# Performance work log

Hardware: AMD Instinct MI355X
Metric: run time of the kernel (lower is better)

## Reference

```python
import math
import jax, jax.numpy as jnp
from jax import lax
import numpy as np

D_MODEL = 2048
BATCH = 8
SEQ = 2048
DEPTH = 2

GRID_W = 64
CTX_LEN = 256
HEAD_DIM = 128
ATT_HEADS = 6
ATT_KV_HEADS = 2
RET_HEADS = 4
RET_DK = 128
RET_DV = 128
SSD_HEADS = 12
SSD_HEAD_DIM = 64
SSD_GROUPS = 2
SSD_STATE = 128
SSD_CONV = 5
ATT_W = ATT_HEADS * HEAD_DIM
KV_W = ATT_KV_HEADS * HEAD_DIM
RET_QK_W = RET_HEADS * RET_DK
RET_W = RET_HEADS * RET_DV
SSD_W = SSD_HEADS * SSD_HEAD_DIM
SSD_BC = SSD_GROUPS * SSD_STATE
CONV_CH = SSD_W + 2 * SSD_BC
D_MIX = ATT_W + RET_W + SSD_W
IN_WIDTHS = (ATT_W, KV_W, KV_W, RET_QK_W, RET_QK_W, RET_W, RET_W, SSD_W, CONV_CH, SSD_HEADS, SSD_HEADS)
D_IN = sum(IN_WIDTHS)
D_FF = -(-8 * D_MODEL // (3 * 256)) * 256
CHUNK = 128
Q_BLOCK = 128
ROPE_THETA = 10000.0
EPS = 1e-6


def rmsnorm(x, g=None):
    xf = x.astype(jnp.float32)
    y = xf * lax.rsqrt(jnp.mean(xf * xf, axis=-1, keepdims=True) + EPS)
    if g is not None:
        y = y * g.astype(jnp.float32)
    return y.astype(x.dtype)


def axial_rope(rows):
    row = jnp.repeat(jnp.arange(rows, dtype=jnp.float32), GRID_W)
    col = jnp.tile(jnp.arange(GRID_W, dtype=jnp.float32), rows)
    n_freq = HEAD_DIM // 4
    inv = ROPE_THETA ** (-jnp.arange(n_freq, dtype=jnp.float32) / n_freq)
    ang = jnp.concatenate([row[:, None] * inv, col[:, None] * inv], axis=-1)
    return jnp.cos(ang), jnp.sin(ang)


def apply_rope(x, cos, sin):
    xf = x.astype(jnp.float32).reshape(*x.shape[:-1], -1, 2)
    x1, x2 = xf[..., 0], xf[..., 1]
    cs, sn = cos[None, :, None, :], sin[None, :, None, :]
    out = jnp.stack([x1 * cs - x2 * sn, x1 * sn + x2 * cs], axis=-1).reshape(x.shape)
    return out.astype(x.dtype)


def dwconv_centred(u, w, b):
    k = w.shape[0]
    out = lax.conv_general_dilated(u, w[:, None, :].astype(u.dtype), window_strides=(1,),
                                   padding=[(k // 2, k // 2)], dimension_numbers=('NWC', 'WIO', 'NWC'),
                                   feature_group_count=u.shape[-1])
    return out + b


def chunked_scan(q, k, v, log_a, s0):
    bsz, L, H, N = q.shape
    P = v.shape[-1]
    nc = L // CHUNK
    f32 = jnp.float32
    qc = q.reshape(bsz, nc, CHUNK, H, N).astype(f32)
    kc = k.reshape(bsz, nc, CHUNK, H, N).astype(f32)
    vc = v.reshape(bsz, nc, CHUNK, H, P).astype(f32)
    acs = jnp.cumsum(log_a.astype(f32).reshape(bsz, nc, CHUNK, H), axis=2)
    tri = jnp.tril(jnp.ones((CHUNK, CHUNK), dtype=bool))
    seg = acs[:, :, :, None, :] - acs[:, :, None, :, :]
    dmat = jnp.exp(jnp.where(tri[None, None, :, :, None], seg, -jnp.inf))
    scores = jnp.einsum('bcihn,bcjhn->bcijh', qc, kc) * dmat
    y_intra = jnp.einsum('bcijh,bcjhp->bcihp', scores, vc)
    decay_end = jnp.exp(acs[:, :, -1:, :] - acs)
    states = jnp.einsum('bcjhn,bcjh,bcjhp->cbhnp', kc, decay_end, vc)
    chunk_decay = jnp.exp(acs[:, :, -1, :]).transpose(1, 0, 2)

    def step(s, inp):
        st, dec = inp
        return s * dec[..., None, None] + st, s

    s_final, s_enter = lax.scan(step, s0.astype(f32), (states, chunk_decay))
    y_inter = jnp.einsum('bcihn,cbhnp,bcih->bcihp', qc, s_enter, jnp.exp(acs))
    return (y_intra + y_inter).reshape(bsz, L, H, P).astype(v.dtype), s_final


def bidir_scan(q, k_f, k_b, v, la_f, la_b, s0_f, s0_b):
    y_f, s_f = chunked_scan(q, k_f, v, la_f, s0_f)
    fl = lambda t: jnp.flip(t, axis=1)
    y_b, s_b = chunked_scan(fl(q), fl(k_b), fl(v), fl(la_b), s0_b)
    return y_f + fl(y_b), s_f, s_b


def block_attention(q, k, v):
    bsz, L, hq, dh = q.shape
    rep = hq // ATT_KV_HEADS
    nb = L // Q_BLOCK
    qb = q.reshape(bsz, nb, Q_BLOCK, ATT_KV_HEADS, rep, dh).transpose(1, 0, 2, 3, 4, 5)
    scale = HEAD_DIM ** -0.5

    def one_block(qi):
        s = jnp.einsum('bqgrd,bkgd->bgrqk', qi, k).astype(jnp.float32) * scale
        pr = jax.nn.softmax(s, axis=-1).astype(v.dtype)
        return jnp.einsum('bgrqk,bkgd->bqgrd', pr, v)

    out = lax.map(one_block, qb)
    return out.transpose(1, 0, 2, 3, 4, 5).reshape(bsz, L, hq * dh)


def token_tensors(h, p, rope):
    bsz, L, _ = h.shape
    splits = [int(s) for s in np.cumsum(IN_WIDTHS)[:-1]]
    aq, ak, av, rq, rk, rv, rg, z, xbc, dtf, dtb = jnp.split(h @ p['w_in'], splits, axis=-1)
    aq = rmsnorm(aq.reshape(bsz, L, ATT_HEADS, HEAD_DIM), p['q_norm_g'])
    ak = rmsnorm(ak.reshape(bsz, L, ATT_KV_HEADS, HEAD_DIM), p['k_norm_g'])
    av = av.reshape(bsz, L, ATT_KV_HEADS, HEAD_DIM)
    rq = rq.reshape(bsz, L, RET_HEADS, RET_DK)
    rk = rk.reshape(bsz, L, RET_HEADS, RET_DK) * (RET_DK ** -0.5)
    rv = rv.reshape(bsz, L, RET_HEADS, RET_DV)
    if rope is not None:
        cos, sin = rope
        aq, ak, rq, rk = (apply_rope(t, cos, sin) for t in (aq, ak, rq, rk))
    xbc = jax.nn.silu(dwconv_centred(xbc, p['conv_w'], p['conv_b']))
    xs, bs, cs = jnp.split(xbc, [SSD_W, SSD_W + SSD_BC], axis=-1)
    hpg = SSD_HEADS // SSD_GROUPS
    xs = xs.reshape(bsz, L, SSD_HEADS, SSD_HEAD_DIM)
    bs = jnp.repeat(bs.reshape(bsz, L, SSD_GROUPS, SSD_STATE), hpg, axis=2)
    cs = jnp.repeat(cs.reshape(bsz, L, SSD_GROUPS, SSD_STATE), hpg, axis=2)
    dt_f = jax.nn.softplus(dtf.astype(jnp.float32) + p['dt_bias_f'].astype(jnp.float32))
    dt_b = jax.nn.softplus(dtb.astype(jnp.float32) + p['dt_bias_b'].astype(jnp.float32))
    la_f = dt_f * -jnp.exp(p['a_log_f'].astype(jnp.float32))
    la_b = dt_b * -jnp.exp(p['a_log_b'].astype(jnp.float32))
    ret_lf = jnp.broadcast_to(jnp.log1p(-jnp.exp2(p['ret_decay_f'].astype(jnp.float32))), (bsz, L, RET_HEADS))
    ret_lb = jnp.broadcast_to(jnp.log1p(-jnp.exp2(p['ret_decay_b'].astype(jnp.float32))), (bsz, L, RET_HEADS))
    return dict(aq=aq, ak=ak, av=av, rq=rq, rk=rk, rv=rv, rg=rg, ret_lf=ret_lf, ret_lb=ret_lb,
                z=z, xs=xs, cs=cs, k_f=bs * dt_f[..., None].astype(bs.dtype),
                k_b=bs * dt_b[..., None].astype(bs.dtype), la_f=la_f, la_b=la_b)


def mixer_output(att, ret, ssd, t, p):
    bsz, L = att.shape[:2]
    ret = rmsnorm(ret).reshape(bsz, L, RET_W) * jax.nn.silu(t['rg'])
    ssd = (ssd + p['d_skip'][:, None] * t['xs']).reshape(bsz, L, SSD_W)
    ssd = rmsnorm(ssd * jax.nn.silu(t['z']), p['ssd_norm_g'])
    return jnp.concatenate([att, ret, ssd], axis=-1) @ p['w_out']


def swiglu(h, p):
    return (jax.nn.silu(h @ p['w_gate']) * (h @ p['w_up'])) @ p['w_down']


def hybrid_layer(x, xc, c, c_ctx, p, rope, last):
    bsz = x.shape[0]
    mod = jax.nn.silu(c) @ p['w_mod'] + p['b_mod']
    mod_c = jax.nn.silu(c_ctx) @ p['w_mod'] + p['b_mod']
    sh1, sc1, g1, sh2, sc2, g2 = [m[:, None, :] for m in jnp.split(mod, 6, axis=-1)]
    shc1, scc1, gc1, shc2, scc2, gc2 = jnp.split(mod_c, 6, axis=-1)

    h = rmsnorm(x, p['pre_mix_g']) * (1 + sc1) + sh1
    hc = rmsnorm(xc, p['pre_mix_g']) * (1 + scc1) + shc1
    t = token_tensors(h, p, rope)
    tc = token_tensors(hc, p, None)

    zr = jnp.zeros((bsz, RET_HEADS, RET_DK, RET_DV), jnp.float32)
    zs = jnp.zeros((bsz, SSD_HEADS, SSD_STATE, SSD_HEAD_DIM), jnp.float32)
    ret_c, rs_f, rs_b = bidir_scan(tc['rq'], tc['rk'], tc['rk'], tc['rv'], tc['ret_lf'], tc['ret_lb'], zr, zr)
    ssd_c, ss_f, ss_b = bidir_scan(tc['cs'], tc['k_f'], tc['k_b'], tc['xs'], tc['la_f'], tc['la_b'], zs, zs)

    k_all = jnp.concatenate([tc['ak'], t['ak']], axis=1)
    v_all = jnp.concatenate([tc['av'], t['av']], axis=1)
    att = block_attention(t['aq'], k_all, v_all)
    ret, _, _ = bidir_scan(t['rq'], t['rk'], t['rk'], t['rv'], t['ret_lf'], t['ret_lb'], rs_f, rs_b)
    ssd, _, _ = bidir_scan(t['cs'], t['k_f'], t['k_b'], t['xs'], t['la_f'], t['la_b'], ss_f, ss_b)
    m = mixer_output(att, ret, ssd, t, p)
    x = x + g1 * rmsnorm(m, p['post_mix_g'])
    f = swiglu(rmsnorm(x, p['pre_ffn_g']) * (1 + sc2) + sh2, p)
    x = x + g2 * rmsnorm(f, p['post_ffn_g'])

    if not last:
        att_c = block_attention(tc['aq'], tc['ak'], tc['av'])
        mc = mixer_output(att_c, ret_c, ssd_c, tc, p)
        xc = xc + gc1 * rmsnorm(mc, p['post_mix_g'])
        fc = swiglu(rmsnorm(xc, p['pre_ffn_g']) * (1 + scc2) + shc2, p)
        xc = xc + gc2 * rmsnorm(fc, p['post_ffn_g'])
    return x, xc


def setup_inputs(seed: int = 0) -> dict:
    key = jax.random.key(seed)
    ks = jax.random.split(key, 32)
    f32 = jnp.float32
    nrm = lambda k, shape, s: jax.random.normal(k, shape, f32) * s
    L = DEPTH
    lo, hi = math.log(1e-3), math.log(1e-1)
    dt_f = jnp.exp(jax.random.uniform(ks[17], (L, SSD_HEADS), f32) * (hi - lo) + lo)
    dt_b = jnp.exp(jax.random.uniform(ks[18], (L, SSD_HEADS), f32) * (hi - lo) + lo)
    base_decay = -5.0 - jnp.arange(RET_HEADS, dtype=f32)
    return {
        "x": nrm(ks[0], (BATCH, SEQ, D_MODEL), 1.0),
        "c": nrm(ks[1], (BATCH, D_MODEL), 1.0),
        "ctx": nrm(ks[2], (BATCH, CTX_LEN, D_MODEL), 1.0),
        "c_ctx": nrm(ks[3], (D_MODEL,), 1.0),
        "w_mod": nrm(ks[4], (L, D_MODEL, 6 * D_MODEL), 0.5 * D_MODEL ** -0.5),
        "b_mod": nrm(ks[5], (L, 6 * D_MODEL), 0.02),
        "pre_mix_g": 1.0 + nrm(ks[6], (L, D_MODEL), 0.02),
        "post_mix_g": 1.0 + nrm(ks[7], (L, D_MODEL), 0.02),
        "pre_ffn_g": 1.0 + nrm(ks[8], (L, D_MODEL), 0.02),
        "post_ffn_g": 1.0 + nrm(ks[9], (L, D_MODEL), 0.02),
        "w_in": nrm(ks[10], (L, D_MODEL, D_IN), D_MODEL ** -0.5),
        "q_norm_g": 1.0 + nrm(ks[11], (L, HEAD_DIM), 0.02),
        "k_norm_g": 1.0 + nrm(ks[12], (L, HEAD_DIM), 0.02),
        "ret_decay_f": base_decay + nrm(ks[13], (L, RET_HEADS), 0.1),
        "ret_decay_b": base_decay + nrm(ks[14], (L, RET_HEADS), 0.1),
        "conv_w": nrm(ks[15], (L, SSD_CONV, CONV_CH), SSD_CONV ** -0.5),
        "conv_b": nrm(ks[16], (L, CONV_CH), 0.02),
        "dt_bias_f": dt_f + jnp.log(-jnp.expm1(-dt_f)),
        "dt_bias_b": dt_b + jnp.log(-jnp.expm1(-dt_b)),
        "a_log_f": jnp.log(jax.random.uniform(ks[19], (L, SSD_HEADS), f32, 1.0, 16.0)),
        "a_log_b": jnp.log(jax.random.uniform(ks[20], (L, SSD_HEADS), f32, 1.0, 16.0)),
        "d_skip": 1.0 + nrm(ks[21], (L, SSD_HEADS), 0.02),
# ... rest of the reference not shown
```

## Files before the change

kernel.hip:

```cpp
#define TAILCUT 49152
#include <hip/hip_runtime.h>
#include <hip/hip_cooperative_groups.h>
#include <cstdio>
#include <cstdint>
namespace cg = cooperative_groups;
__device__ __forceinline__ int otid() { int t = threadIdx.x; asm volatile("" : "+v"(t)); return t; }
namespace pg8 {
#define PG8_LAS __attribute__((address_space(3)))
typedef unsigned short bf16_t;
typedef short bf16x8 __attribute__((ext_vector_type(8)));
typedef float f32x4 __attribute__((ext_vector_type(4)));
typedef unsigned u32x4 __attribute__((ext_vector_type(4)));
constexpr int BM = 256, BK = 64, HALF = 128, HTB = HALF * BK * 2  , STAGE_BYTES = 8 * HTB, NXCD = 8, WGM = 8;

__host__ __device__ __forceinline__ int lds_byte(int r, int c) { const int st = (r >> 4) * 2 + (c >> 5), rr = r & 15, cc = c & 31, ob = rr * 64 + cc * 2; return st * 1024 + (ob ^ (((ob >> 9) & 1) << 5)); }
__host__ __device__ __forceinline__ void stage_rc(int b, int& R, int& C) { const int st = b / 1024, sb = b % 1024, swz = sb ^ (((sb >> 9) & 1) << 5); R = (st >> 1) * 16 + swz / 64; C = (st & 1) * 32 + (swz % 64) / 2; }
__host__ __device__ __forceinline__ int perm32(int rho) { const int n = rho >> 4, i = rho & 15; return 8 * (i >> 2) + 4 * n + (i & 3); }

struct Unit { int pm, pn; };
struct Gemm { const bf16_t* A; const bf16_t* Bt; int M, N, K; };

struct StaticOrder {
    int nM, nN, nwg, G, c;
    __host__ __device__ void init(int M, int N, int G_, int c_) { nM = M / BM; nN = N / BM; nwg = nM * nN; G = G_; c = c_; }
    __host__ __device__ bool next(int i, Unit& u) const {
        const long L = (long)i * G + c; if (L >= nwg) return false;
        int wgid = (int)L; { const int q = nwg / NXCD, r = nwg % NXCD, xcd = wgid % NXCD, off = wgid / NXCD; wgid = (xcd < r ? xcd * (q + 1) : r * (q + 1) + (xcd - r) * q) + off; }
        const int nig = WGM * nN, gid = wgid / nig, fm = gid * WGM, gsz = (nM - fm) < WGM ? (nM - fm) : WGM;
        u.pm = fm + ((wgid % nig) % gsz); u.pn = (wgid % nig) / gsz; return true;
    }
    __device__ __forceinline__ void a_ready(const Unit&) const {}
    __device__ __forceinline__ void done(const Unit&) const {}
};

__device__ __forceinline__ unsigned cvt_pk_bf16(float lo, float hi) { unsigned r; asm volatile("v_cvt_pk_bf16_f32 %0, %1, %2" : "=v"(r) : "v"(lo), "v"(hi)); return r; }
typedef float f32x2 __attribute__((ext_vector_type(2)));
__device__ __forceinline__ float silu_f(float x) { return x * __builtin_amdgcn_rcpf(1.0f + __builtin_amdgcn_exp2f(-1.4426950408889634f * x)); }
struct EpiStore {
    static constexpr bool PERM = true, AFTER_DRAIN = false;
    bf16_t* O; int ldc; float* dt; int dt_pn;
    __device__ __forceinline__ void operator()(const f32x4 (&acc)[2][2][4][2], const Unit& u, int wr, int wc, int fr, int fq) const {
        const int row0 = u.pm * BM + wr * 64 + fr; const int col0 = u.pn * BM + wc * 32 + 8 * fq;
#pragma unroll
        for (int ai = 0; ai < 2; ++ai)
#pragma unroll
            for (int m = 0; m < 4; ++m) { bf16_t* rowp = O + (size_t)(row0 + ai * HALF + m * 16) * ldc + col0;
#pragma unroll
                for (int bj = 0; bj < 2; ++bj) { const f32x4 v0 = acc[ai][bj][m][0], v1 = acc[ai][bj][m][1];
                    u32x4 w; w.x = cvt_pk_bf16(v0[0], v0[1]); w.y = cvt_pk_bf16(v0[2], v0[3]); w.z = cvt_pk_bf16(v1[0], v1[1]); w.w = cvt_pk_bf16(v1[2], v1[3]);
                    *(u32x4*)(rowp + bj * HALF) = w; } }
        if (dt != nullptr && u.pn == dt_pn && wc == 0 && fq < 3) {
#pragma unroll
            for (int ai = 0; ai < 2; ++ai)
#pragma unroll
                for (int m = 0; m < 4; ++m) { float* d = dt + (size_t)(row0 + ai * HALF + m * 16) * 24 + 8 * fq;
                    *(f32x4*)d = acc[ai][0][m][0]; *(f32x4*)(d + 4) = acc[ai][0][m][1]; }
        }
    }
};
struct EpiSwiglu {
    static constexpr bool PERM = true, AFTER_DRAIN = false;
    bf16_t* O; int ldc;
    __device__ __forceinline__ void operator()(const f32x4 (&acc)[2][2][4][2], const Unit& u, int wr, int wc, int fr, int fq) const {
        const int row0 = u.pm * BM + wr * 64 + fr; const int col0 = u.pn * HALF + wc * 32 + 8 * fq;
#pragma unroll
        for (int ai = 0; ai < 2; ++ai)
#pragma unroll
            for (int m = 0; m < 4; ++m) { bf16_t* rowp = O + (size_t)(row0 + ai * HALF + m * 16) * ldc + col0;
                const f32x4 g0 = acc[ai][0][m][0], g1 = acc[ai][0][m][1], u0 = acc[ai][1][m][0], u1 = acc[ai][1][m][1];
                u32x4 w; w.x = cvt_pk_bf16(silu_f(g0[0]) * u0[0], silu_f(g0[1]) * u0[1]); w.y = cvt_pk_bf16(silu_f(g0[2]) * u0[2], silu_f(g0[3]) * u0[3]);
                w.z = cvt_pk_bf16(silu_f(g1[0]) * u1[0], silu_f(g1[1]) * u1[1]); w.w = cvt_pk_bf16(silu_f(g1[2]) * u1[2], silu_f(g1[3]) * u1[3]);
                *(u32x4*)rowp = w; }
    }
};
struct InprojOrder {
    StaticOrder base; int G, c, skip;
    __device__ void init(int G_, int c_, int skip_) { base.init(16384, 5632, G_, c_); G = G_; c = c_; skip = skip_; }
    __device__ bool next(int i, Unit& u) const {
        if (base.next(i, u)) return true;
        const int j = i * G + c - base.nwg, nextra = skip ? 96 : 176;
        if (j >= nextra) return false;
        const int jj = j >> 3; u.pm = 64 + (j & 7); u.pn = skip ? (jj < 2 ? 3 + jj : (jj < 6 ? 5 + jj : 10 + jj)) : jj; return true;
    }
// ... 762 lines not shown
        __builtin_amdgcn_s_waitcnt(0);
        unsigned nloc = b.st[0], nx = b.st[1];
        if (nloc == 0u) { xcd_barrier_complete(bar, b.x, nloc, nx); b.st[0] = nloc; b.st[1] = nx; }
        const unsigned old = xb_add(&bar[XB_XSUB(b.x)], 1u);
        const unsigned gen = old / nloc;
        if (old + 1u == (gen + 1u) * nloc) {
            __builtin_amdgcn_fence(__ATOMIC_RELEASE, "agent");
            asm volatile("s_waitcnt vmcnt(0)" ::: "memory");
            const unsigned og = xb_add(&bar[XB_TOP], 1u);
            const unsigned tg = og / nx;
            if (og + 1u == (tg + 1u) * nx) xb_add(&bar[XB_TOPGEN], 1u);
            else XB_SPIN(xb_ld(&bar[XB_TOPGEN]) == tg, bar);
            __builtin_amdgcn_fence(__ATOMIC_ACQUIRE, "agent");
            xb_add(&bar[XB_XGEN(b.x)], 1u);
            asm volatile("s_waitcnt vmcnt(0)" ::: "memory");
        } else {
            XB_SPIN(xb_ld(&bar[XB_XGEN(b.x)]) == gen, bar);
            __builtin_amdgcn_fence(__ATOMIC_ACQUIRE, "agent");
            asm volatile("s_waitcnt vmcnt(0)" ::: "memory");
        }
    }
    __syncthreads();
}

#ifndef TAILCUT
#define TAILCUT 5632
#endif
#ifndef MK_PER_PHASE
#define MK_PER_PHASE 0
#endif
constexpr int NPHASE = 3 + 2 * 9;
__global__ void __launch_bounds__(512, 2) hybrid_fwd(KArgs a) {
    extern __shared__ __attribute__((aligned(16))) unsigned char lds[];
    cg::grid_group grid = cg::this_grid();
    volatile LAS unsigned* bst = (volatile LAS unsigned*)((LAS unsigned char*)lds + LDS_BYTES - 64);
    if (threadIdx.x < 2) bst[threadIdx.x] = 0u;
    __syncthreads();
    XcdBarrier xbar = xcd_barrier_post((unsigned*)(a.ws + WS_BAR), bst);
    const int G = gridDim.x, NGW = G * 8; const long GT = (long)G * 512;
#define PH_VARS() const int tid = otid(), lane = tid & 63, wid = __builtin_amdgcn_readfirstlane(tid >> 6), gw = blockIdx.x * 8 + wid; const long gtid = (long)blockIdx.x * 512 + tid; (void)lane; (void)gw; (void)gtid; \
    int zq = 0; asm volatile("" : "+s"(zq)); unsigned char* ws = (unsigned char*)(__attribute__((address_space(1))) unsigned char*)a.ws + zq; \
    float* ROPE = (float*)(ws + WS_ROPE); float* MOD = (float*)(ws + WS_MOD); float* MODP = (float*)(ws + WS_MODP); \
    bf16_t* WIN_T = (bf16_t*)(ws + WS_WIN); bf16_t* WOUT_T = (bf16_t*)(ws + WS_WOUT); bf16_t* WGU_T = (bf16_t*)(ws + WS_WGU); bf16_t* WD_T = (bf16_t*)(ws + WS_WD); \
    bf16_t* ACT = (bf16_t*)(ws + WS_ACT); bf16_t* PROJ = (bf16_t*)(ws + WS_PROJ); bf16_t* CV = (bf16_t*)(ws + WS_CV); bf16_t* MF = (bf16_t*)(ws + WS_MF); \
    float* XC = (float*)(ws + WS_XC); float* MASK = (float*)(ws + WS_MASK); float* DT = (float*)(ws + WS_DT); bf16_t* XB = (bf16_t*)(ws + WS_XB); (void)XB; float* OUTP = (float*)((__attribute__((address_space(1))) float*)a.out + zq); \
    (void)ROPE; (void)MOD; (void)MODP; (void)WIN_T; (void)WOUT_T; (void)WGU_T; (void)WD_T; (void)ACT; (void)PROJ; (void)CV; (void)MF; (void)XC; (void)MASK; (void)DT; (void)OUTP;
#define INP(i) ((const float*)(__attribute__((address_space(1))) const float*)a.in[(i) + zq])
    int phase = 0; bool dup_l0 = false; (void)dup_l0;
#ifndef PHMASK
#define PHMASK 0xFFF
#endif
#ifndef ATTN_BODY
#define ATTN_BODY attn_body3
#endif
#ifndef LIN_BODY
#define LIN_BODY lin_body3
#endif
#ifndef MIXMASK
#define MIXMASK 7
#endif
#ifndef MIXDUP
#define MIXDUP 0
#endif
#define MIX_DUP(n) (((MIXDUP) >> (n)) & 1)
#define MIX_EN(n) (((MIXMASK) >> (n)) & 1)
#ifndef DUPMASK
#define DUPMASK 0
#endif
#ifndef DUP0MASK
#define DUP0MASK 0
#endif
#define PH_DUP(n) ((((DUPMASK) >> (n)) & 1) + ((((DUP0MASK) >> (n)) & 1) && dup_l0))
#define PH_EN(n) (((PHMASK) >> (n)) & 1)
#define IN_PH() (a.ph_lo <= phase && phase < a.ph_hi)
#define END_PH() do { if (a.ph_lo <= phase && phase + 1 < a.ph_hi) { if (a.ph_lo < 0) grid.sync(); else { XcdBarrier xb2_ = xbar; asm volatile("" : "+s"(xb2_.bar), "+s"(xb2_.x)); xcd_barrier(xb2_); } } ++phase; } while (0)

#define CONVERT_ITEMS(lo_, hi_, w0_, nw_) do { float* scr_ = (float*)lds + wid * 4096; \
    for (int it_ = (lo_) + (w0_); it_ < (hi_); it_ += (nw_)) { const int cl_ = it_ / 24576; int r_ = it_ - cl_ * 24576; \
        if (r_ < 5632) { transpose_item(INP(I_WIN) + (size_t)cl_ * DM * DIN, DM, DIN, 176, WIN_T + (size_t)cl_ * DINP * DM, 0, scr_, r_, lane); continue; } r_ -= 5632; \
        if (r_ < 2048) { transpose_item(INP(I_WOUT) + (size_t)cl_ * DM * DM, DM, DM, 64, WOUT_T + (size_t)cl_ * DM * DM, 0, scr_, r_, lane); continue; } r_ -= 2048; \
        if (r_ < 5632) { transpose_item(INP(I_WGATE) + (size_t)cl_ * DM * DFF, DM, DFF, 176, WGU_T + (size_t)cl_ * 2 * DFF * DM, 1, scr_, r_, lane); continue; } r_ -= 5632; \
        if (r_ < 5632) { transpose_item(INP(I_WUP) + (size_t)cl_ * DM * DFF, DM, DFF, 176, WGU_T + (size_t)cl_ * 2 * DFF * DM, 2, scr_, r_, lane); continue; } r_ -= 5632; \
        transpose_item(INP(I_WDOWN) + (size_t)cl_ * DFF * DM, DFF, DM, 64, WD_T + (size_t)cl_ * DM * DFF, 0, scr_, r_, lane); } } while (0)
    if (PH_EN(0) && IN_PH()) for (int rep_ = 0; rep_ < 1 + PH_DUP(0); ++rep_) { if (rep_) __syncthreads(); PH_VARS();
        CONVERT_ITEMS(0, 5632, gw, NGW); CONVERT_ITEMS(TAILCUT, 49152, gw, NGW);
        __syncthreads();
        float* sl = (float*)lds;
        for (int it = blockIdx.x; it < 2 * 16 * 24; it += G) {
            const int l = it / 384, r2 = it - l * 384, kc = r2 / 24, cb = r2 - kc * 24;
            for (int i = tid; i < 9 * 128; i += 512) { const int r = i >> 7, k = i & 127; const float cv = r < 8 ? INP(I_C)[r * DM + kc * 128 + k] : INP(I_CCTX)[kc * 128 + k]; sl[i] = silu_acc(cv); }
            __syncthreads();
            const int n = cb * 512 + tid; const float* wp = INP(I_WMOD) + ((size_t)l * DM + kc * 128) * 12288 + n;
            float acc[9];
#pragma unroll
            for (int r = 0; r < 9; ++r) acc[r] = 0.f;
            for (int k0 = 0; k0 < 128; k0 += 16) { float wv[16];
#pragma unroll
                for (int k = 0; k < 16; ++k) wv[k] = __builtin_nontemporal_load(wp + (size_t)(k0 + k) * 12288);
#pragma unroll
                for (int k = 0; k < 16; ++k) {
#pragma unroll
                    for (int r = 0; r < 9; ++r) acc[r] += sl[r * 128 + k0 + k] * wv[k]; } }
#pragma unroll
            for (int r = 0; r < 9; ++r) MODP[((size_t)(kc * 2 + l) * 9 + r) * 12288 + n] = acc[r];
            __syncthreads();
        }
        for (long i = gtid; i < 2048; i += GT) { const int pos = (int)i >> 5, f = (int)i & 31; const float inv = powf(10000.f, -(float)f * (1.f / 32.f)); const float ang = (float)pos * inv;
            ROPE[2 * i] = cosf(ang); ROPE[2 * i + 1] = sinf(ang); }
    }
    END_PH();
    if (PH_EN(1) && IN_PH()) for (int rep_ = 0; rep_ < 1 + PH_DUP(1); ++rep_) { if (rep_) __syncthreads(); PH_VARS();
        for (long i = gtid; i < 2 * 9 * 12288; i += GT) { const int l = (int)(i / (9 * 12288)), rem = (int)(i - (long)l * 9 * 12288), r = rem / 12288, n = rem - r * 12288;
            float s = INP(I_BMOD)[l * 12288 + n];
#pragma unroll
            for (int kc = 0; kc < 16; ++kc) s += MODP[((size_t)(kc * 2 + l) * 9 + r) * 12288 + n];
            const int ch_ = n >> 11, k_ = n & 2047;
            if (ch_ == 1) s = (1.0f + s) * INP(I_PREMIX)[l * DM + k_]; else if (ch_ == 2) s = s * INP(I_POSTMIX)[l * DM + k_];
            else if (ch_ == 4) s = (1.0f + s) * INP(I_PREFFN)[l * DM + k_]; else if (ch_ == 5) s = s * INP(I_POSTFFN)[l * DM + k_];
            MOD[i] = s; }
    }
    END_PH();
#ifdef EXTRA_SYNCS
    for (int es_ = 0; es_ < EXTRA_SYNCS; ++es_) xcd_barrier(xbar);
#endif
    if (PH_EN(2) && IN_PH()) for (int rep_ = 0; rep_ < 1 + PH_DUP(2); ++rep_) { if (rep_) __syncthreads(); PH_VARS();
        for (int row = gw; row < MTOT; row += NGW) {
            const float* xin = row < MLAT ? INP(I_X) + (size_t)row * DM : INP(I_CTX) + (size_t)(row - MLAT) * DM;
            row_op<false, false>(xin, nullptr, nullptr, nullptr, nullptr, nullptr, mod_vec(MOD, 0, row, 1), mod_vec(MOD, 0, row, 0), ACT + (size_t)row * DM, lane);
        }
    }
    END_PH();

    for (int l_it = 0; l_it < 2; ++l_it) {
        int l = l_it; asm volatile("" : "+s"(l));
        const int Mcur = (l == 1) ? MLAT : MTOT; dup_l0 = (l == 0);
        if (PH_EN(3) && IN_PH()) for (int rep_ = 0; rep_ < 1 + PH_DUP(3); ++rep_) { if (rep_) __syncthreads(); PH_VARS();
            pg8::Gemm g{ACT, WIN_T + (size_t)l * DINP * DM, MTOT, DINP, DM}; pg8::InprojOrder S; S.init(G, (int)blockIdx.x, l);
            pg8::EpiStore E{PROJ, DINP, DT, C_DT / 256};
            pg8::gemm_phase<pg8::EpiStore, pg8::InprojOrder, true, true>((PG8_LAS unsigned char*)lds, g, S, E);
            if (l == 0) {
                const int nb_ = (1584 - 6 * G > 0 && 1584 - 6 * G < G) ? 1584 - 6 * G : 0;
                if (TAILCUT > 5632 && (int)blockIdx.x >= nb_) CONVERT_ITEMS(5632, (TAILCUT < 18944 ? TAILCUT : 18944), ((int)blockIdx.x - nb_) * 8 + wid, (G - nb_) * 8);
            }
        }
        END_PH();
        if (PH_EN(4) && IN_PH()) for (int rep_ = 0; rep_ < 1 + PH_DUP(4); ++rep_) { if (rep_) __syncthreads(); PH_VARS();
            const float* qg = INP(I_QG) + l * 128; const float* kg = INP(I_KG) + l * 128;
            if (rep_ == 0) for (int row = gw; row < MTOT; row += 3 * NGW) {
                if (row + 2 * NGW < MTOT) { const int rows[3] = {row, row + NGW, row + 2 * NGW}; prep_rows<3>(PROJ, rows, ROPE, qg, kg, lane); }
                else { for (int r2 = row; r2 < MTOT; r2 += NGW) { const int rows[1] = {r2}; prep_rows<1>(PROJ, rows, ROPE, qg, kg, lane); } } }
            const float* cw = INP(I_CONVW) + (size_t)l * 5 * CVW; const float* cbias = INP(I_CONVB) + (size_t)l * CVW;
            for (int u = gw; u < (MTOT / 32) * 10; u += NGW) {
                const int rc = u / 10, cgp = u - rc * 10, r0 = rc * 32, ch = cgp * 128 + 2 * lane;
                int S0, S1; if (r0 < MLAT) { S0 = r0 & ~(SEQ - 1); S1 = S0 + SEQ; } else { S0 = MLAT + ((r0 - MLAT) & ~(CTXL - 1)); S1 = S0 + CTXL; }
                float w0[5], w1[5];
#pragma unroll
                for (int k = 0; k < 5; ++k) { w0[k] = cw[k * CVW + ch]; w1[k] = cw[k * CVW + ch + 1]; }
                const float b0 = cbias[ch], b1 = cbias[ch + 1];
                unsigned uw[36];
#pragma unroll
                for (int i = 0; i < 36; ++i) uw[i] = ld_u(PROJ, r0 - 2 + i, S0, S1, ch);
#pragma unroll
                for (int i = 0; i < 32; ++i) { const int row = r0 + i;
                    const float y0 = b0 + w0[0] * bflo(uw[i]) + w0[1] * bflo(uw[i + 1]) + w0[2] * bflo(uw[i + 2]) + w0[3] * bflo(uw[i + 3]) + w0[4] * bflo(uw[i + 4]);
                    const float y1 = b1 + w1[0] * bfhi(uw[i]) + w1[1] * bfhi(uw[i + 1]) + w1[2] * bfhi(uw[i + 2]) + w1[3] * bfhi(uw[i + 3]) + w1[4] * bfhi(uw[i + 4]);
                    *(unsigned*)(CV + (size_t)row * CVW + ch) = pkbf(pg8::silu_f(y0), pg8::silu_f(y1)); }
            }
            for (int u = gw; u < NBATCH * 24; u += NGW) {
                const int b = u / 24, rem = u - b * 24, dir = rem / 12, h = rem - dir * 12;
                const float bias = INP(dir ? I_DTBB : I_DTBF)[l * 12 + h]; const float A = expf(INP(dir ? I_ALB : I_ALF)[l * 12 + h]);
                float* mq = MASK + ((size_t)(b * 16 + h) * 4 + 2 * dir) * NKEY; float* mkk = mq + NKEY;
                float la[36], ldt[36];
                RSBAR();
#pragma unroll
                for (int i = 0; i < 36; ++i) { const int p = i * 64 + lane; int n = p; if (dir) { const int bp = 2303 - p; n = bp < SEQ ? CTXL + bp : bp - SEQ; }
                    const int row = n < CTXL ? MLAT + b * CTXL + n : b * SEQ + n - CTXL; la[i] = DT[(size_t)row * 24 + dir * 12 + h]; }
                RSBAR();
#pragma unroll
                for (int i = 0; i < 36; ++i) { const float dt = softplus_hw(la[i] + bias); la[i] = -dt * A; ldt[i] = __builtin_amdgcn_logf(dt); }
                float carry = 0.f;
#pragma unroll
                for (int i = 0; i < 36; ++i) { float inc = la[i];
#pragma unroll
                    for (int o = 1; o < 64; o <<= 1) { const float v = __shfl_up(inc, o); if (lane >= o) inc += v; }
                    const float run = carry + inc; carry += __shfl(inc, 63);
                    const int p = i * 64 + lane; int n = p; if (dir) { const int bp = 2303 - p; n = bp < SEQ ? CTXL + bp : bp - SEQ; }
                    mq[n] = run * LOG2E; mkk[n] = run * LOG2E - ldt[i]; }
            }
            for (long i = gtid; i < (long)NBATCH * 4 * NKEY; i += GT) { const int b = (int)(i / (4 * NKEY)), rem = (int)(i - (long)b * 4 * NKEY), h = rem / NKEY, n = rem - h * NKEY;
                const float lf = log1pf(-exp2f(INP(I_RDF)[l * 4 + h])), lb = log1pf(-exp2f(INP(I_RDB)[l * 4 + h]));
                const float vf = lf * (float)n * LOG2E, vb = lb * (float)(n < CTXL ? CTXL - n : 2560 - n) * LOG2E;
                float* m = MASK + ((size_t)(b * 16 + 12 + h) * 4) * NKEY; m[n] = vf; m[NKEY + n] = vf; m[2 * NKEY + n] = vb; m[3 * NKEY + n] = vb; }
        }
        END_PH();
        if (PH_EN(5) && IN_PH()) for (int rep_ = 0; rep_ < 1 + PH_DUP(5); ++rep_) { if (rep_) __syncthreads(); PH_VARS();
            const int NU = 1024 + (l == 0 ? 128 : 0);
            const int vcu = (G % 8 == 0) ? ((int)blockIdx.x % 8) * (G / 8) + (int)blockIdx.x / 8 : (int)blockIdx.x;
            for (int mrep_ = 0; mrep_ < 1 + MIX_DUP(0); ++mrep_) if (MIX_EN(0)) for (int u = vcu; u < NU; u += G) {
                int b, job, qrow0, ctx_row0, lat_row0, NT, qn0, tq0; bool latq;
                if (u < 1024) { const int r = u >> 8, k = u & 255, qblk = k & 7, kb = k >> 3; b = kb & 7; job = r * 4 + (kb >> 3); qrow0 = b * SEQ + qblk * 256; NT = 36; latq = true; qn0 = CTXL + qblk * 256; tq0 = qblk * 256; }
                else { const int uu = u - 1024; b = uu & 7; job = uu >> 3; qrow0 = MLAT + b * CTXL; NT = 4; latq = false; qn0 = 0; tq0 = 0; }
                ctx_row0 = MLAT + b * CTXL; lat_row0 = b * SEQ;
// ... 14 lines not shown
                const int tid_u = otid(), lane_u = tid_u & 63, wid = __builtin_amdgcn_readfirstlane(tid_u >> 6), hi = lane_u >> 5, r32 = lane_u & 31; (void)hi; (void)r32; (void)wid;
                    const int h = job - 6; mx::f32x16 o[4];
                    mx::LIN_BODY<1>(PROJ + (size_t)qrow0 * DINP + C_RQ + h * 128, PROJ + C_RK + h * 128, PROJ + C_RV + h * 128, DINP, ctx_row0, lat_row0, NT,
                                    MASK + ((size_t)(b * 16 + 12 + h) * 4) * NKEY, qn0, tq0, latq, o, (char*)lds);
                    float ss[16];
#pragma unroll
                    for (int r = 0; r < 16; ++r) { float s = 0.f;
#pragma unroll
                        for (int d0 = 0; d0 < 4; ++d0) s += o[d0][r] * o[d0][r];
#pragma unroll
                        for (int of = 1; of < 32; of <<= 1) s += __shfl_xor(s, of);
                        ss[r] = rsqrtf(s * (1.f / 128.f) + EPSN); }
                    unsigned short gv[16][4];
                    mx::SBAR_();
#pragma unroll
                    for (int r = 0; r < 16; ++r) { const size_t row = (size_t)qrow0 + wid * 32 + mx::crow(r, hi);
#pragma unroll
                        for (int d0 = 0; d0 < 4; ++d0) gv[r][d0] = __builtin_nontemporal_load(PROJ + row * DINP + C_RG + h * 128 + 32 * d0 + r32); }
                    mx::SBAR_();
#pragma unroll
                    for (int r = 0; r < 16; ++r) { const size_t row = (size_t)qrow0 + wid * 32 + mx::crow(r, hi);
#pragma unroll
                        for (int d0 = 0; d0 < 4; ++d0) ACT[row * DM + 768 + h * 128 + 32 * d0 + r32] = mx::f2bf(o[d0][r] * ss[r] * pg8::silu_f(mx::bf2f(gv[r][d0]))); }
            }
            for (int mrep_ = 0; mrep_ < 1 + MIX_DUP(2); ++mrep_) if (MIX_EN(2)) for (int u = vcu; u < NU; u += G) {
                int b, job, qrow0, ctx_row0, lat_row0, NT, qn0, tq0; bool latq;
                if (u < 1024) { const int r = u >> 8, k = u & 255, qblk = k & 7, kb = k >> 3; b = kb & 7; job = r * 4 + (kb >> 3); qrow0 = b * SEQ + qblk * 256; NT = 36; latq = true; qn0 = CTXL + qblk * 256; tq0 = qblk * 256; }
                else { const int uu = u - 1024; b = uu & 7; job = uu >> 3; qrow0 = MLAT + b * CTXL; NT = 4; latq = false; qn0 = 0; tq0 = 0; }
                ctx_row0 = MLAT + b * CTXL; lat_row0 = b * SEQ;
                if (job < 10) continue;
                __syncthreads();
                const int tid_u = otid(), lane_u = tid_u & 63, wid = __builtin_amdgcn_readfirstlane(tid_u >> 6), hi = lane_u >> 5, r32 = lane_u & 31; (void)hi; (void)r32; (void)wid;
                    const int p = job - 10, g = p / 3; mx::f32x16 o[4];
                    mx::LIN_BODY<2>(CV + (size_t)qrow0 * CVW + 1024 + g * 128, CV + 768 + g * 128, CV + p * 128, CVW, ctx_row0, lat_row0, NT,
                                    MASK + ((size_t)(b * 16 + 2 * p) * 4) * NKEY, qn0, tq0, latq, o, (char*)lds);
                    const float ds0 = INP(I_DSKIP)[l * 12 + 2 * p], ds1 = INP(I_DSKIP)[l * 12 + 2 * p + 1];
                    unsigned short xv[16][4], zv[16][4];
                    mx::SBAR_();
#pragma unroll
                    for (int r = 0; r < 16; ++r) { const size_t row = (size_t)qrow0 + wid * 32 + mx::crow(r, hi);
#pragma unroll
                        for (int d0 = 0; d0 < 4; ++d0) { xv[r][d0] = CV[row * CVW + p * 128 + 32 * d0 + r32]; zv[r][d0] = __builtin_nontemporal_load(PROJ + row * DINP + C_Z + p * 128 + 32 * d0 + r32); } }
                    mx::SBAR_();
#pragma unroll
                    for (int r = 0; r < 16; ++r) { const size_t row = (size_t)qrow0 + wid * 32 + mx::crow(r, hi);
#pragma unroll
                        for (int d0 = 0; d0 < 4; ++d0) ACT[row * DM + 1280 + p * 128 + 32 * d0 + r32] = mx::f2bf((o[d0][r] + (d0 < 2 ? ds0 : ds1) * mx::bf2f(xv[r][d0])) * pg8::silu_f(mx::bf2f(zv[r][d0]))); }
            }
        }
        END_PH();
        if (PH_EN(6) && IN_PH()) for (int rep_ = 0; rep_ < 1 + PH_DUP(6); ++rep_) { if (rep_) __syncthreads(); PH_VARS();
            const float* sg = INP(I_SSDG) + (size_t)l * 768;
            f32x4 gv[3];
#pragma unroll
            for (int j = 0; j < 3; ++j) gv[j] = *(const f32x4*)(sg + j * 256 + lane * 4);
            for (int row0 = gw; row0 < Mcur; row0 += 3 * NGW) {
                u32x2 w[3][3];
                RSBAR();
#pragma unroll
                for (int q = 0; q < 3; ++q) { const int row = row0 + q * NGW;
#pragma unroll
                    for (int j = 0; j < 3; ++j) w[q][j] = (row < Mcur) ? *(const u32x2*)(ACT + (size_t)row * DM + 1280 + j * 256 + lane * 4) : (u32x2){0u, 0u}; }
                RSBAR();
#pragma unroll
                for (int q = 0; q < 3; ++q) { const int row = row0 + q * NGW; f32x4 v[3]; float ss = 0.f;
#pragma unroll
                    for (int j = 0; j < 3; ++j) { v[j] = (f32x4){bflo(w[q][j].x), bfhi(w[q][j].x), bflo(w[q][j].y), bfhi(w[q][j].y)};
                        ss += (v[j].x * v[j].x + v[j].y * v[j].y) + (v[j].z * v[j].z + v[j].w * v[j].w); }
                    const float rstd = rsqrtf(wave_sum(ss) * (1.f / 768.f) + EPSN);
                    if (row < Mcur) {
#pragma unroll
                        for (int j = 0; j < 3; ++j) { const f32x4 y = (v[j] * rstd) * gv[j]; u32x2 o; o.x = pkbf(y.x, y.y); o.y = pkbf(y.z, y.w);
                            *(u32x2*)(ACT + (size_t)row * DM + 1280 + j * 256 + lane * 4) = o; } } }
            }
        }
        END_PH();
        if (PH_EN(7) && IN_PH()) for (int rep_ = 0; rep_ < 1 + PH_DUP(7); ++rep_) { if (rep_) __syncthreads(); PH_VARS();
            pg8::Gemm g{ACT, WOUT_T + (size_t)l * DM * DM, Mcur, DM, DM}; pg8::StaticOrder S; S.init(Mcur, DM, G, (int)blockIdx.x);
            pg8::EpiStore E{MF, DM, nullptr, -1};
            pg8::gemm_phase<pg8::EpiStore, pg8::StaticOrder, true, true>((PG8_LAS unsigned char*)lds, g, S, E);
            if (l == 0) {
                const int nb_ = (576 - 2 * G > 0 && 576 - 2 * G < G) ? 576 - 2 * G : 0;
                if (TAILCUT > 18944 && (int)blockIdx.x >= nb_) CONVERT_ITEMS(18944, (TAILCUT < 24576 ? TAILCUT : 24576), ((int)blockIdx.x - nb_) * 8 + wid, (G - nb_) * 8);
            }
        }
        END_PH();
        if (PH_EN(8) && IN_PH()) for (int rep_ = 0; rep_ < 1 + PH_DUP(8); ++rep_) { if (rep_) __syncthreads(); PH_VARS();
            for (int row = gw; row < Mcur; row += NGW) {
                bf16_t* xb = XB + (size_t)row * DM;
                if (l == 0) { const float* xin = row < MLAT ? INP(I_X) + (size_t)row * DM : INP(I_CTX) + (size_t)(row - MLAT) * DM;
                    row_op<false, true>(xin, nullptr, MF + (size_t)row * DM, mod_vec(MOD, l, row, 2), nullptr, xb,
                                        mod_vec(MOD, l, row, 4), mod_vec(MOD, l, row, 3), ACT + (size_t)row * DM, lane); }
                else row_op<true, true>(nullptr, xb, MF + (size_t)row * DM, mod_vec(MOD, l, row, 2), nullptr, xb,
                                        mod_vec(MOD, l, row, 4), mod_vec(MOD, l, row, 3), ACT + (size_t)row * DM, lane);
            }
        }
        END_PH();
        if (PH_EN(9) && IN_PH()) for (int rep_ = 0; rep_ < 1 + PH_DUP(9); ++rep_) { if (rep_) __syncthreads(); PH_VARS();
            pg8::Gemm g{ACT, WGU_T + (size_t)l * 2 * DFF * DM, Mcur, 2 * DFF, DM}; pg8::StaticOrder S; S.init(Mcur, 2 * DFF, G, (int)blockIdx.x);
            pg8::EpiSwiglu E{PROJ, DFF};
            pg8::gemm_phase<pg8::EpiSwiglu, pg8::StaticOrder, true, true>((PG8_LAS unsigned char*)lds, g, S, E);
        }
        END_PH();
        if (PH_EN(10) && IN_PH()) for (int rep_ = 0; rep_ < 1 + PH_DUP(10); ++rep_) { if (rep_) __syncthreads(); PH_VARS();
            pg8::Gemm g{PROJ, WD_T + (size_t)l * DM * DFF, Mcur, DM, DFF}; pg8::StaticOrder S; S.init(Mcur, DM, G, (int)blockIdx.x);
            pg8::EpiStore E{MF, DM, nullptr, -1};
            pg8::gemm_phase<pg8::EpiStore, pg8::StaticOrder, true, true>((PG8_LAS unsigned char*)lds, g, S, E);
            if (l == 0) {
                const int nb_ = (576 - 2 * G > 0 && 576 - 2 * G < G) ? 576 - 2 * G : 0;
                if (TAILCUT > 24576 && (int)blockIdx.x >= nb_) CONVERT_ITEMS(24576, TAILCUT, ((int)blockIdx.x - nb_) * 8 + wid, (G - nb_) * 8);
            }
        }
        END_PH();
        if (PH_EN(11) && IN_PH()) for (int rep_ = 0; rep_ < 1 + PH_DUP(11); ++rep_) { if (rep_) __syncthreads(); PH_VARS();
            for (int row = gw; row < Mcur; row += NGW) {
                bf16_t* xb = XB + (size_t)row * DM;
                if (l == 0) row_op<true, true>(nullptr, xb, MF + (size_t)row * DM, mod_vec(MOD, l, row, 5), nullptr, xb,
                                               mod_vec(MOD, 1, row, 1), mod_vec(MOD, 1, row, 0), ACT + (size_t)row * DM, lane);
                else row_op<true, false>(nullptr, xb, MF + (size_t)row * DM, mod_vec(MOD, l, row, 5), OUTP + (size_t)row * DM, nullptr,
                                         nullptr, nullptr, nullptr, lane);
            }
        }
        END_PH();
    }
#undef IN_PH
#undef END_PH
}

extern "C" void kernel_launch(void* const* d_in, const int* in_sizes, int n_in, void* d_out, int out_size, void* d_ws, size_t ws_size, hipStream_t stream) {
    static int grid = 0;
    if (grid == 0) {
        if (n_in != N_IN || out_size != MLAT * DM || ws_size < WS_END) { fprintf(stderr, "kernel_launch: unexpected shapes: n_in %d out %d ws %zu (need %zu)\n", n_in, out_size, ws_size, (size_t)WS_END); grid = -1; return; }
        int dev = 0, cus = 0, per_cu = 0;
        if (hipGetDevice(&dev) != hipSuccess || hipDeviceGetAttribute(&cus, hipDeviceAttributeMultiprocessorCount, dev) != hipSuccess) { grid = -1; return; }
        if (hipFuncSetAttribute((const void*)hybrid_fwd, hipFuncAttributeMaxDynamicSharedMemorySize, LDS_BYTES) != hipSuccess) { fprintf(stderr, "kernel_launch: hipFuncSetAttribute failed\n"); grid = -1; return; }
        if (hipOccupancyMaxActiveBlocksPerMultiprocessor(&per_cu, (const void*)hybrid_fwd, 512, LDS_BYTES) != hipSuccess || per_cu < 1) { fprintf(stderr, "kernel_launch: occupancy query gave %d\n", per_cu); per_cu = 1; }
        (void)hipGetLastError();
        grid = cus * 1;
        fprintf(stderr, "kernel_launch: grid %d (cus %d, per_cu %d), ws %zu\n", grid, cus, per_cu, ws_size);
    }
    if (grid < 0) return;
    if (hipMemsetAsync((char*)d_ws + WS_BAR, 0, XCD_BAR_WORDS * 4, stream) != hipSuccess) { fprintf(stderr, "kernel_launch: memset failed\n"); return; }
    KArgs a{};
    for (int i = 0; i < N_IN; ++i) a.in[i] = (const float*)d_in[i];
    a.out = (float*)d_out; a.ws = (unsigned char*)d_ws;
#if MK_PER_PHASE
    for (int ph = 0; ph < NPHASE; ++ph) { a.ph_lo = ph; a.ph_hi = ph + 1; hipLaunchKernelGGL(hybrid_fwd, dim3(grid), dim3(512), LDS_BYTES, stream, a); }
#else
#ifndef MK_PH_HI
#define MK_PH_HI NPHASE
#endif
    a.ph_lo = 0; a.ph_hi = MK_PH_HI;
    void* args[] = {&a};
    hipError_t e = hipLaunchCooperativeKernel((void*)hybrid_fwd, dim3(grid), dim3(512), args, LDS_BYTES, stream);
    if (e != hipSuccess) fprintf(stderr, "kernel_launch: cooperative launch failed: %s (grid %d)\n", hipGetErrorString(e), grid);
#endif
}
```

Measured before the change: 4.384 ms.

## Defer layer-1 adaLN modulation GEMV and reduction into layer-0 phases

```diff
diff --git a/kernel.hip b/kernel.hip
--- a/kernel.hip
+++ b/kernel.hip
@@ -1,4 +1,4 @@
-#define TAILCUT 49152
+#define TAILCUT 43520
 #include <hip/hip_runtime.h>
 #include <hip/hip_cooperative_groups.h>
 #include <cstdio>
@@ -927,42 +927,45 @@
         if (r_ < 5632) { transpose_item(INP(I_WGATE) + (size_t)cl_ * DM * DFF, DM, DFF, 176, WGU_T + (size_t)cl_ * 2 * DFF * DM, 1, scr_, r_, lane); continue; } r_ -= 5632; \
         if (r_ < 5632) { transpose_item(INP(I_WUP) + (size_t)cl_ * DM * DFF, DM, DFF, 176, WGU_T + (size_t)cl_ * 2 * DFF * DM, 2, scr_, r_, lane); continue; } r_ -= 5632; \
         transpose_item(INP(I_WDOWN) + (size_t)cl_ * DFF * DM, DFF, DM, 64, WD_T + (size_t)cl_ * DM * DFF, 0, scr_, r_, lane); } } while (0)
+#define GEMV_ITEMS(lo_, hi_, b0_, nbk_) do { float* sl = (float*)lds; for (int it = (lo_) + (b0_); it < (hi_); it += (nbk_)) { \
+            const int l = it / 384, r2 = it - l * 384, kc = r2 / 24, cb = r2 - kc * 24; \
+            for (int i = tid; i < 9 * 128; i += 512) { const int r = i >> 7, k = i & 127; const float cv = r < 8 ? INP(I_C)[r * DM + kc * 128 + k] : INP(I_CCTX)[kc * 128 + k]; sl[i] = silu_acc(cv); } \
+            __syncthreads(); \
+            const int n = cb * 512 + tid; const float* wp = INP(I_WMOD) + ((size_t)l * DM + kc * 128) * 12288 + n; \
+            float acc[9]; \
+    _Pragma("unroll") \
+            for (int r = 0; r < 9; ++r) acc[r] = 0.f; \
+            for (int k0 = 0; k0 < 128; k0 += 16) { float wv[16]; \
+    _Pragma("unroll") \
+                for (int k = 0; k < 16; ++k) wv[k] = __builtin_nontemporal_load(wp + (size_t)(k0 + k) * 12288); \
+    _Pragma("unroll") \
+                for (int k = 0; k < 16; ++k) { \
+    _Pragma("unroll") \
+                    for (int r = 0; r < 9; ++r) acc[r] += sl[r * 128 + k0 + k] * wv[k]; } } \
+    _Pragma("unroll") \
+            for (int r = 0; r < 9; ++r) MODP[((size_t)(kc * 2 + l) * 9 + r) * 12288 + n] = acc[r]; \
+            __syncthreads(); \
+    } } while (0)
+#define MOD_REDUCE(lo_, hi_) do { \
+        for (long i = (lo_) + gtid; i < (hi_); i += GT) { const int l = (int)(i / (9 * 12288)), rem = (int)(i - (long)l * 9 * 12288), r = rem / 12288, n = rem - r * 12288; \
+            float s = INP(I_BMOD)[l * 12288 + n]; \
+    _Pragma("unroll") \
+            for (int kc = 0; kc < 16; ++kc) s += MODP[((size_t)(kc * 2 + l) * 9 + r) * 12288 + n]; \
+            const int ch_ = n >> 11, k_ = n & 2047; \
+            if (ch_ == 1) s = (1.0f + s) * INP(I_PREMIX)[l * DM + k_]; else if (ch_ == 2) s = s * INP(I_POSTMIX)[l * DM + k_]; \
+            else if (ch_ == 4) s = (1.0f + s) * INP(I_PREFFN)[l * DM + k_]; else if (ch_ == 5) s = s * INP(I_POSTFFN)[l * DM + k_]; \
+            MOD[i] = s; } \
+    } while (0)
     if (PH_EN(0) && IN_PH()) for (int rep_ = 0; rep_ < 1 + PH_DUP(0); ++rep_) { if (rep_) __syncthreads(); PH_VARS();
         CONVERT_ITEMS(0, 5632, gw, NGW); CONVERT_ITEMS(TAILCUT, 49152, gw, NGW);
         __syncthreads();
-        float* sl = (float*)lds;
-        for (int it = blockIdx.x; it < 2 * 16 * 24; it += G) {
-            const int l = it / 384, r2 = it - l * 384, kc = r2 / 24, cb = r2 - kc * 24;
-            for (int i = tid; i < 9 * 128; i += 512) { const int r = i >> 7, k = i & 127; const float cv = r < 8 ? INP(I_C)[r * DM + kc * 128 + k] : INP(I_CCTX)[kc * 128 + k]; sl[i] = silu_acc(cv); }
-            __syncthreads();
-            const int n = cb * 512 + tid; const float* wp = INP(I_WMOD) + ((size_t)l * DM + kc * 128) * 12288 + n;
-            float acc[9];
-#pragma unroll
-            for (int r = 0; r < 9; ++r) acc[r] = 0.f;
-            for (int k0 = 0; k0 < 128; k0 += 16) { float wv[16];
-#pragma unroll
-                for (int k = 0; k < 16; ++k) wv[k] = __builtin_nontemporal_load(wp + (size_t)(k0 + k) * 12288);
-#pragma unroll
-                for (int k = 0; k < 16; ++k) {
-#pragma unroll
-                    for (int r = 0; r < 9; ++r) acc[r] += sl[r * 128 + k0 + k] * wv[k]; } }
-#pragma unroll
-            for (int r = 0; r < 9; ++r) MODP[((size_t)(kc * 2 + l) * 9 + r) * 12288 + n] = acc[r];
-            __syncthreads();
-        }
+        GEMV_ITEMS(0, 384, (int)blockIdx.x, G);
         for (long i = gtid; i < 2048; i += GT) { const int pos = (int)i >> 5, f = (int)i & 31; const float inv = powf(10000.f, -(float)f * (1.f / 32.f)); const float ang = (float)pos * inv;
             ROPE[2 * i] = cosf(ang); ROPE[2 * i + 1] = sinf(ang); }
     }
     END_PH();
     if (PH_EN(1) && IN_PH()) for (int rep_ = 0; rep_ < 1 + PH_DUP(1); ++rep_) { if (rep_) __syncthreads(); PH_VARS();
-        for (long i = gtid; i < 2 * 9 * 12288; i += GT) { const int l = (int)(i / (9 * 12288)), rem = (int)(i - (long)l * 9 * 12288), r = rem / 12288, n = rem - r * 12288;
-            float s = INP(I_BMOD)[l * 12288 + n];
-#pragma unroll
-            for (int kc = 0; kc < 16; ++kc) s += MODP[((size_t)(kc * 2 + l) * 9 + r) * 12288 + n];
-            const int ch_ = n >> 11, k_ = n & 2047;
-            if (ch_ == 1) s = (1.0f + s) * INP(I_PREMIX)[l * DM + k_]; else if (ch_ == 2) s = s * INP(I_POSTMIX)[l * DM + k_];
-            else if (ch_ == 4) s = (1.0f + s) * INP(I_PREFFN)[l * DM + k_]; else if (ch_ == 5) s = s * INP(I_POSTFFN)[l * DM + k_];
-            MOD[i] = s; }
+        MOD_REDUCE(0, 9 * 12288);
     }
     END_PH();
 #ifdef EXTRA_SYNCS
@@ -1143,10 +1146,12 @@
             if (l == 0) {
                 const int nb_ = (576 - 2 * G > 0 && 576 - 2 * G < G) ? 576 - 2 * G : 0;
                 if (TAILCUT > 18944 && (int)blockIdx.x >= nb_) CONVERT_ITEMS(18944, (TAILCUT < 24576 ? TAILCUT : 24576), ((int)blockIdx.x - nb_) * 8 + wid, (G - nb_) * 8);
+                if ((int)blockIdx.x >= nb_) { __syncthreads(); GEMV_ITEMS(384, 768, (int)blockIdx.x - nb_, G - nb_); }
             }
         }
         END_PH();
         if (PH_EN(8) && IN_PH()) for (int rep_ = 0; rep_ < 1 + PH_DUP(8); ++rep_) { if (rep_) __syncthreads(); PH_VARS();
+            if (l == 0) MOD_REDUCE(9 * 12288, 2 * 9 * 12288);
             for (int row = gw; row < Mcur; row += NGW) {
                 bf16_t* xb = XB + (size_t)row * DM;
                 if (l == 0) { const float* xin = row < MLAT ? INP(I_X) + (size_t)row * DM : INP(I_CTX) + (size_t)(row - MLAT) * DM;
```

Measured after the change: 4.342 ms. Within noise of the previous version (-1.0%).
